# Kernel tuning notes

Hardware: AMD Instinct MI355X
Metric: run time of the kernel (lower is better)

## Reference

```python
import jax, jax.numpy as jnp
from jax import lax

D_MODEL = 1024
BATCH = 4
SEQ = 4096
DEPTH = 2
DEC_BATCH = 128
DEC_SEQ = 1
PAST_LEN = 8192

N_MIXERS = 2
HEAD_DIM = 64
RWKV_HEADS = D_MODEL // HEAD_DIM
DECAY_LORA = 64
AAA_LORA = 64
GATE_LORA = 128
N_MIX_VEC = 6
ATT_HEADS = D_MODEL // HEAD_DIM
KV_HEADS = 4
GROUP = ATT_HEADS // KV_HEADS
WINDOW = 128
ATT_BLOCK = 128
ROPE_DIM = HEAD_DIM // 4
ROPE_THETA = 500000.0
D_FF = 4 * D_MODEL
N_RWKV = (DEPTH + N_MIXERS - 1) // N_MIXERS
N_ATTN = DEPTH // N_MIXERS
NORM_EPS = 1e-6
LNX_EPS = 64e-5
N_ADA = 6


def rms_norm(x, g):
    xf = x.astype(jnp.float32)
    y = xf * lax.rsqrt(jnp.mean(xf * xf, axis=-1, keepdims=True) + NORM_EPS)
    return (y * g.astype(jnp.float32)).astype(x.dtype)


def ada_params(c, w, b):
    m = jax.nn.silu(c) @ w + b
    m = m.reshape(c.shape[0], N_ADA, 1, D_MODEL)
    return [m[:, i] for i in range(N_ADA)]


def pre_norm(x, g, shift, scale):
    return rms_norm(x, g) * (1 + scale) + shift


def rope_partial(x, pos):
    half = ROPE_DIM // 2
    inv_freq = ROPE_THETA ** (-jnp.arange(half, dtype=jnp.float32) / half)
    ang = pos.astype(jnp.float32)[:, None] * inv_freq[None, :]
    cos = jnp.cos(ang)[:, None, :]
    sin = jnp.sin(ang)[:, None, :]
    xf = x[..., :ROPE_DIM].astype(jnp.float32)
    x1, x2 = xf[..., :half], xf[..., half:]
    rot = jnp.concatenate([x1 * cos - x2 * sin, x2 * cos + x1 * sin], axis=-1).astype(x.dtype)
    return jnp.concatenate([rot, x[..., ROPE_DIM:]], axis=-1)


def sink_softmax(scores, sink):
    s = sink[:, :, None, None]
    m = jnp.maximum(jnp.max(scores, axis=-1, keepdims=True), s)
    p = jnp.exp(scores - m)
    return p / (jnp.sum(p, axis=-1, keepdims=True) + jnp.exp(s - m))


def sq_relu_mlp(h, w_up, w_down):
    return jnp.square(jax.nn.relu(h @ w_up)) @ w_down


def wkv7_step(state, inp):
    r_t, w_t, k_t, v_t, a_t, b_t = inp
    sa = jnp.einsum('bhij,bhj->bhi', state, a_t)
    state = (state * w_t[:, :, None, :] + sa[..., None] * b_t[:, :, None, :]
             + v_t[..., None] * k_t[:, :, None, :])
    y = jnp.einsum('bhij,bhj->bhi', state, r_t)
    return state, y


def rwkv7_time_mix(h, shift_prev, wkv_prev, mix, w_r, w_k, w_v, w_o, w0, w1, w2,
                   a0, a1, a2, g1, g2, k_k, k_a, r_k, lnx_g, lnx_b):
    B, S, D = h.shape
    H, N = RWKV_HEADS, HEAD_DIM
    f32 = jnp.float32
    prev = jnp.concatenate([shift_prev[:, None, :].astype(h.dtype), h[:, :-1]], axis=1)
    xx = prev - h
    xr, xw, xk, xv, xa, xg = [h + xx * mix[i] for i in range(N_MIX_VEC)]
    r = xr @ w_r
    k = xk @ w_k
    v = xv @ w_v
    w = -jax.nn.softplus(-(w0 + jnp.tanh(xw @ w1) @ w2)) - 0.5
    a = jax.nn.sigmoid(a0 + (xa @ a1) @ a2)
    g = jax.nn.sigmoid(xg @ g1) @ g2
    heads = lambda t: t.reshape(B, S, H, N).astype(f32)
    kk = heads(k * k_k)
    kk = kk / jnp.maximum(jnp.sqrt(jnp.sum(kk * kk, axis=-1, keepdims=True)), 1e-12)
    k = k * (1 + (a - 1) * k_a)
    r_h, k_h, v_h, a_h = heads(r), heads(k), heads(v), heads(a)
    decay = jnp.exp(-jnp.exp(heads(w)))
    seq_first = lambda t: jnp.moveaxis(t, 1, 0)
    xs = tuple(seq_first(t) for t in (r_h, decay, k_h, v_h, -kk, kk * a_h))
    state, y = lax.scan(wkv7_step, wkv_prev.astype(f32), xs)
    y = jnp.moveaxis(y, 0, 1)
    mu = jnp.mean(y, axis=-1, keepdims=True)
    var = jnp.mean(jnp.square(y - mu), axis=-1, keepdims=True)
    y = ((y - mu) * lax.rsqrt(var + LNX_EPS) * lnx_g.astype(f32).reshape(H, N)
         + lnx_b.astype(f32).reshape(H, N))
    bonus = jnp.sum(r_h * k_h * r_k.astype(f32), axis=-1, keepdims=True) * v_h
    out = ((y + bonus).reshape(B, S, D).astype(h.dtype) * g) @ w_o
    return out, h[:, -1], state.astype(wkv_prev.dtype)


def qkv_proj(h, w_qkv, b_qkv, pos):
    B, S, _ = h.shape
    qkv = h @ w_qkv + b_qkv
    nq, nk = ATT_HEADS * HEAD_DIM, KV_HEADS * HEAD_DIM
    q = qkv[..., :nq].reshape(B, S, ATT_HEADS, HEAD_DIM)
    k = qkv[..., nq:nq + nk].reshape(B, S, KV_HEADS, HEAD_DIM)
    v = qkv[..., nq + nk:].reshape(B, S, KV_HEADS, HEAD_DIM)
    return rope_partial(q, pos), rope_partial(k, pos), v


def swa_prompt(h, w_qkv, b_qkv, w_o, sink):
    B, S, _ = h.shape
    pos = jnp.arange(S, dtype=jnp.int32)
    q, k, v = qkv_proj(h, w_qkv, b_qkv, pos)
    nb = S // ATT_BLOCK
    qb = q.reshape(B, nb, ATT_BLOCK, KV_HEADS, GROUP, HEAD_DIM)
    kb = k.reshape(B, nb, ATT_BLOCK, KV_HEADS, HEAD_DIM)
    vb = v.reshape(B, nb, ATT_BLOCK, KV_HEADS, HEAD_DIM)

    def with_prev(t):
        prev = jnp.concatenate([jnp.zeros_like(t[:, :1]), t[:, :-1]], axis=1)
        return jnp.concatenate([prev, t], axis=2)

    kw, vw = with_prev(kb), with_prev(vb)
    scores = jnp.einsum('bnqkgd,bnskd->bnkgqs', qb, kw,
                        preferred_element_type=jnp.float32) * (HEAD_DIM ** -0.5)
    blk = jnp.arange(nb, dtype=jnp.int32)[:, None, None]
    qpos = blk * ATT_BLOCK + jnp.arange(ATT_BLOCK, dtype=jnp.int32)[None, :, None]
    kpos = (blk - 1) * ATT_BLOCK + jnp.arange(2 * ATT_BLOCK, dtype=jnp.int32)[None, None, :]
    mask = (kpos <= qpos) & (kpos >= qpos - WINDOW) & (kpos >= 0)
    scores = jnp.where(mask[None, :, None, None], scores, -jnp.inf)
    probs = sink_softmax(scores, sink.astype(jnp.float32).reshape(KV_HEADS, GROUP)).astype(h.dtype)
    o = jnp.einsum('bnkgqs,bnskd->bnqkgd', probs, vw).reshape(B, S, ATT_HEADS * HEAD_DIM)
    w_keep = min(WINDOW, S)
    return o @ w_o, k[:, S - w_keep:], v[:, S - w_keep:]


def swa_sample(h, k_buf, v_buf, w_qkv, b_qkv, w_o, sink):
    B, S, _ = h.shape
    W = k_buf.shape[1]
    qpos = PAST_LEN + jnp.arange(S, dtype=jnp.int32)
    q, k, v = qkv_proj(h, w_qkv, b_qkv, qpos)
    k_all = jnp.concatenate([k_buf.astype(k.dtype), k], axis=1)
    v_all = jnp.concatenate([v_buf.astype(v.dtype), v], axis=1)
    kpos = jnp.concatenate([PAST_LEN - W + jnp.arange(W, dtype=jnp.int32), qpos])
    mask = (kpos[None, :] <= qpos[:, None]) & (kpos[None, :] >= qpos[:, None] - WINDOW)
    qg = q.reshape(B, S, KV_HEADS, GROUP, HEAD_DIM)
    scores = jnp.einsum('bqkgd,bskd->bkgqs', qg, k_all,
                        preferred_element_type=jnp.float32) * (HEAD_DIM ** -0.5)
    scores = jnp.where(mask, scores, -jnp.inf)
    probs = sink_softmax(scores, sink.astype(jnp.float32).reshape(KV_HEADS, GROUP)).astype(h.dtype)
    o = jnp.einsum('bkgqs,bskd->bqkgd', probs, v_all).reshape(B, S, ATT_HEADS * HEAD_DIM)
    return o @ w_o, k_all[:, S:], v_all[:, S:]


def setup_inputs(seed: int = 0) -> dict:
    key = jax.random.key(seed)
    ks = iter(jax.random.split(key, 64))
    f32 = jnp.float32

    def nrm(shape, scale):
        return jax.random.normal(next(ks), shape, f32) * scale

    def uni(shape, lo, hi):
        return jax.random.uniform(next(ks), shape, f32, lo, hi)

    D, H, N = D_MODEL, RWKV_HEADS, HEAD_DIM
    w_buf = min(WINDOW, PAST_LEN)
    qkv_out = (ATT_HEADS + 2 * KV_HEADS) * HEAD_DIM
    return {
        'x_prompt': nrm((BATCH, SEQ, D), 1.0),
        'x_sample': nrm((DEC_BATCH, DEC_SEQ, D), 1.0),
        'c_prompt': nrm((BATCH, D), 1.0),
        'c_sample': nrm((DEC_BATCH, D), 1.0),
        'state_wkv': nrm((N_RWKV, DEC_BATCH, H, N, N), 0.3),
        'state_shift': nrm((N_RWKV, DEC_BATCH, D), 1.0),
        'cache_k': nrm((N_ATTN, DEC_BATCH, w_buf, KV_HEADS, HEAD_DIM), 1.0),
        'cache_v': nrm((N_ATTN, DEC_BATCH, w_buf, KV_HEADS, HEAD_DIM), 1.0),
        'norm1_g': 1.0 + nrm((DEPTH, D), 0.05),
        'norm2_g': 1.0 + nrm((DEPTH, D), 0.05),
        'ada_w': nrm((DEPTH, D, N_ADA * D), 0.5 * D ** -0.5),
        'ada_b': nrm((DEPTH, N_ADA * D), 0.02),
        'mlp_up': nrm((DEPTH, D, D_FF), D ** -0.5),
        'mlp_down': nrm((DEPTH, D_FF, D), D_FF ** -0.5),
        'final_g': 1.0 + nrm((D,), 0.05),
        'rw_mix': uni((N_RWKV, N_MIX_VEC, D), 0.0, 1.0),
        'rw_wr': nrm((N_RWKV, D, D), D ** -0.5),
        'rw_wk': nrm((N_RWKV, D, D), D ** -0.5),
        'rw_wv': nrm((N_RWKV, D, D), D ** -0.5),
        'rw_wo': nrm((N_RWKV, D, D), D ** -0.5),
        'rw_w0': uni((N_RWKV, D), -6.0, 1.0),
        'rw_w1': nrm((N_RWKV, D, DECAY_LORA), D ** -0.5),
        'rw_w2': nrm((N_RWKV, DECAY_LORA, D), 0.5 * DECAY_LORA ** -0.5),
        'rw_a0': nrm((N_RWKV, D), 0.5),
        'rw_a1': nrm((N_RWKV, D, AAA_LORA), D ** -0.5),
        'rw_a2': nrm((N_RWKV, AAA_LORA, D), 0.5 * AAA_LORA ** -0.5),
        'rw_g1': nrm((N_RWKV, D, GATE_LORA), D ** -0.5),
        'rw_g2': nrm((N_RWKV, GATE_LORA, D), GATE_LORA ** -0.5),
        'rw_kk': 0.85 + nrm((N_RWKV, D), 0.05),
        'rw_ka': 1.0 + nrm((N_RWKV, D), 0.05),
        'rw_rk': nrm((N_RWKV, H, N), 0.1),
        'rw_lnx_g': 1.0 + nrm((N_RWKV, D), 0.05),
        'rw_lnx_b': nrm((N_RWKV, D), 0.02),
        'at_wqkv': nrm((N_ATTN, D, qkv_out), D ** -0.5),
        'at_bqkv': nrm((N_ATTN, qkv_out), 0.02),
        'at_wo': nrm((N_ATTN, ATT_HEADS * HEAD_DIM, D), (ATT_HEADS * HEAD_DIM) ** -0.5),
        'at_sink': nrm((N_ATTN, ATT_HEADS), 1.0),
    }


def reference(x_prompt, x_sample, c_prompt, c_sample, state_wkv, state_shift, cache_k, cache_v,
              norm1_g, norm2_g, ada_w, ada_b, mlp_up, mlp_down, final_g,
              rw_mix, rw_wr, rw_wk, rw_wv, rw_wo, rw_w0, rw_w1, rw_w2, rw_a0, rw_a1, rw_a2,
              rw_g1, rw_g2, rw_kk, rw_ka, rw_rk, rw_lnx_g, rw_lnx_b,
              at_wqkv, at_bqkv, at_wo, at_sink):
    xp, xs = x_prompt, x_sample
    bp = xp.shape[0]
    wkv_p, wkv_s, sh_p, sh_s = [], [], [], []
    k_p, k_s, v_p, v_s = [], [], [], []
    for i in range(DEPTH):
        mp = ada_params(c_prompt, ada_w[i], ada_b[i])
        ms = ada_params(c_sample, ada_w[i], ada_b[i])
        hp = pre_norm(xp, norm1_g[i], mp[0], mp[1])
        hs = pre_norm(xs, norm1_g[i], ms[0], ms[1])
        j = i // N_MIXERS
        if i % N_MIXERS == 0:
            prm = (rw_mix[j], rw_wr[j], rw_wk[j], rw_wv[j], rw_wo[j], rw_w0[j], rw_w1[j], rw_w2[j],
                   rw_a0[j], rw_a1[j], rw_a2[j], rw_g1[j], rw_g2[j], rw_kk[j], rw_ka[j], rw_rk[j],
                   rw_lnx_g[j], rw_lnx_b[j])
            zero_shift = jnp.zeros((bp, D_MODEL), hp.dtype)
            zero_wkv = jnp.zeros((bp, RWKV_HEADS, HEAD_DIM, HEAD_DIM), hp.dtype)
            op, shift_new_p, wkv_new_p = rwkv7_time_mix(hp, zero_shift, zero_wkv, *prm)
            os_, shift_new_s, wkv_new_s = rwkv7_time_mix(hs, state_shift[j], state_wkv[j], *prm)
            sh_p.append(shift_new_p)
# ... rest of the reference not shown
```

## Files before the change

### kernel.hip

```cpp
#include <hip/hip_runtime.h>
#include <hip/hip_cooperative_groups.h>
#include <cstdio>
namespace cg = cooperative_groups;

typedef unsigned short u16;
typedef __attribute__((ext_vector_type(8))) short bf16x8;
typedef __attribute__((ext_vector_type(4))) float f32x4;

constexpr int NP = 16384, MROWS = 16512, MPAD = 16640;
constexpr int NTHR = 512;
constexpr size_t MEG = 1048576;
constexpr int LDH = 1088, LDU = 4160;

constexpr size_t O_Y = 0, O_WKVP = 16908288, O_WKVS = 17170432, O_SHP = 25559040, O_SHS = 25563136,
                 O_KP = 25694208, O_KS = 25825280, O_VP = 30019584, O_VS = 30150656;

constexpr size_t WT_WR = 0, WT_WK = WT_WR + 1024 * LDH, WT_WV = WT_WK + 1024 * LDH, WT_WO = WT_WV + 1024 * LDH,
                 WT_W1 = WT_WO + 1024 * LDH, WT_A1 = WT_W1 + 64 * LDH, WT_G1 = WT_A1 + 64 * LDH, WT_W2 = WT_G1 + 128 * LDH,
                 WT_A2 = WT_W2 + 65536, WT_G2 = WT_A2 + 65536, WT_UP0 = WT_G2 + 131072, WT_DN0 = WT_UP0 + 4096 * LDH,
                 WT_QKV = WT_DN0 + 1024 * LDU, WT_WO1 = WT_QKV + 1536 * LDH, WT_UP1 = WT_WO1 + 1024 * LDH,
                 WT_DN1 = WT_UP1 + 4096 * LDH, WT_END = WT_DN1 + 1024 * LDU;
constexpr size_t WS_WT = 0;
constexpr size_t WS_H = WS_WT + WT_END * 2;
constexpr size_t WS_ZR = WS_H + (size_t)MPAD * LDH * 2;
constexpr size_t WS_MOD = WS_ZR + (size_t)LDH * 2;
constexpr size_t WS_TAB = WS_MOD + (size_t)2 * 132 * 6144 * 4;
constexpr size_t WS_HS = WS_H + (size_t)MROWS * LDH * 2;
constexpr size_t WS_RK = WS_TAB + (size_t)4097 * 8 * 8;
constexpr size_t WS_BAR = WS_RK + (size_t)MPAD * 16 * 4;
constexpr size_t WS_S = WS_BAR + 16384;
constexpr size_t RSZ = (size_t)MROWS * 1024 * 2;
constexpr size_t S_ADAWT = WS_S, S_SILUC = S_ADAWT + (size_t)2 * 6144 * LDH * 2;
constexpr size_t S_R = WS_S, S_K = S_R + RSZ, S_V = S_K + RSZ, S_EW = S_V + RSZ, S_A = S_EW + RSZ,
                 S_WH = S_A + RSZ, S_AH = S_WH + (size_t)MPAD * 64 * 2, S_GH = S_AH + (size_t)MPAD * 64 * 2,
                 S_RW_END = S_GH + (size_t)MPAD * 128 * 2;
constexpr size_t S_UP = WS_S;
constexpr size_t S_Q = WS_S, S_O = S_Q + (size_t)MPAD * 1024 * 2, S_KB = S_O + (size_t)MPAD * LDH * 2,
                 S_VT = S_KB + (size_t)MPAD * 256 * 2;
constexpr size_t WS_END = S_RW_END;
static_assert(S_UP + (size_t)MPAD * LDU * 2 <= WS_END, "up fits");
static_assert(S_VT + (size_t)16 * 64 * 4096 * 2 <= WS_END, "attn fits");
static_assert(WS_END <= 282000000, "ws fits sum of inputs");

constexpr int LDS_ROW = 144;
constexpr int LDS_A_BYTES = 256 * LDS_ROW;
constexpr int LDS_B_BYTES = 128 * LDS_ROW;
constexpr int LDS_STAGE = LDS_A_BYTES + LDS_B_BYTES;
constexpr int LDS_BYTES = 115712;

struct Params {
  const float *x_prompt, *x_sample, *c_prompt, *c_sample, *state_wkv, *state_shift, *cache_k, *cache_v;
  const float *norm1_g, *norm2_g, *ada_w, *ada_b, *mlp_up, *mlp_down, *final_g;
  const float *rw_mix, *rw_wr, *rw_wk, *rw_wv, *rw_wo, *rw_w0, *rw_w1, *rw_w2, *rw_a0, *rw_a1, *rw_a2, *rw_g1, *rw_g2,
      *rw_kk, *rw_ka, *rw_rk, *rw_lnx_g, *rw_lnx_b;
  const float *at_wqkv, *at_bqkv, *at_wo, *at_sink;
  float* out;
  char* ws;
};

__device__ __forceinline__ u16 f2bf(float f) {
  unsigned u = __float_as_uint(f);
  u += 0x7fffu + ((u >> 16) & 1u);
  return (u16)(u >> 16);
}
__device__ __forceinline__ float bf2f(u16 h) { return __uint_as_float(((unsigned)h) << 16); }
__device__ __forceinline__ float bflo(unsigned w) { return __uint_as_float(w << 16); }
__device__ __forceinline__ float bfhi(unsigned w) { return __uint_as_float(w & 0xffff0000u); }
__device__ __forceinline__ unsigned pack2(float a, float b) {
  unsigned r;
  asm volatile("v_cvt_pk_bf16_f32 %0, %1, %2" : "=v"(r) : "v"(a), "v"(b));
  return r;
}
__device__ __forceinline__ uint2 pack4(f32x4 v) { return uint2{pack2(v[0], v[1]), pack2(v[2], v[3])}; }
__device__ __forceinline__ float h2f(u16 h) { return (float)__builtin_bit_cast(_Float16, h); }
__device__ __forceinline__ u16 f2h(float f) { return __builtin_bit_cast(u16, (_Float16)f); }
__device__ __forceinline__ float sigmoidf_(float x) { return 1.f / (1.f + __expf(-x)); }

template <int CTRL>
__device__ __forceinline__ float dppf(float x) {
  return __int_as_float(__builtin_amdgcn_update_dpp(0, __float_as_int(x), CTRL, 0xf, 0xf, true));
}
__device__ __forceinline__ float rowsum16(float x) {
  x += dppf<0xB1>(x);
  x += dppf<0x4E>(x);
  x += dppf<0x124>(x);
  x += dppf<0x128>(x);
  return x;
}
__device__ __forceinline__ float rowmax16(float x) {
  x = fmaxf(x, dppf<0xB1>(x));
  x = fmaxf(x, dppf<0x4E>(x));
  x = fmaxf(x, dppf<0x124>(x));
  x = fmaxf(x, dppf<0x128>(x));
  return x;
}
__device__ __forceinline__ float wavesum(float x) {
#pragma unroll
  for (int o = 32; o > 0; o >>= 1) x += __shfl_xor(x, o);
  return x;
}
__device__ __forceinline__ float wavemax(float x) {
#pragma unroll
  for (int o = 32; o > 0; o >>= 1) x = fmaxf(x, __shfl_xor(x, o));
  return x;
}
__device__ __forceinline__ int bidx_of(int row) { return row < NP ? (row >> 12) : (4 + row - NP); }

#define XB_TMO      128
#define XB_XCNT(j)  (256  + 64 * (j))
#define XB_XSUB(j)  (1280 + 64 * (j))
#define XB_XGEN(j)  (2304 + 64 * (j))
#define XB_TOP      3328
#define XB_TOPGEN   3392
#define XCD_BAR_WORDS 3456
#define XB_SPIN_CAP (1u << 22)
#define LAS __attribute__((address_space(3)))
__device__ __forceinline__ unsigned xb_ld(unsigned* p) { return __hip_atomic_load(p, __ATOMIC_RELAXED, __HIP_MEMORY_SCOPE_AGENT); }
__device__ __forceinline__ unsigned xb_add(unsigned* p, unsigned v) { return __hip_atomic_fetch_add(p, v, __ATOMIC_RELAXED, __HIP_MEMORY_SCOPE_AGENT); }
__device__ __forceinline__ unsigned xb_xcc_id() { return (unsigned)__builtin_amdgcn_s_getreg((3 << 11) | 20) & 0xFu; }
#define XB_SPIN(cond, bar) do { unsigned _sp = 0; while (cond) { __builtin_amdgcn_s_sleep(1); \
    if ((++_sp & 255u) == 0u) { if (xb_ld(&(bar)[XB_TMO])) break; if (_sp > XB_SPIN_CAP) { atomicAdd(&(bar)[XB_TMO], 1u); break; } } } } while (0)
struct XcdBarrier {
  unsigned* bar;
  unsigned x;
  volatile LAS unsigned* st;
};
__device__ __forceinline__ XcdBarrier xcd_barrier_post(unsigned* bar, volatile LAS unsigned* st) {
  XcdBarrier b;
  b.bar = bar;
  b.x = xb_xcc_id();
  b.st = st;
  if (threadIdx.x == 0) (void)xb_add(&bar[XB_XCNT(b.x)], 1u);
  return b;
}
__device__ __forceinline__ void xcd_barrier_complete(unsigned* bar, unsigned x, unsigned& nloc, unsigned& nx) {
  const unsigned G = gridDim.x * gridDim.y * gridDim.z;
  unsigned sum, cnt, mine, sp = 0u;
  for (;;) {
    sum = 0u; cnt = 0u; mine = 0u;
#pragma unroll
    for (unsigned j = 0; j < 16; ++j) {
      const unsigned c = xb_ld(&bar[XB_XCNT(j)]);
      sum += c;
      cnt += (c > 0u) ? 1u : 0u;
      mine = (j == x) ? c : mine;
    }
    if (sum == G) break;
    __builtin_amdgcn_s_sleep(1);
    if ((++sp & 255u) == 0u) {
      if (xb_ld(&bar[XB_TMO])) break;
      if (sp > XB_SPIN_CAP) { atomicAdd(&bar[XB_TMO], 1u); break; }
    }
  }
  nloc = mine > 0u ? mine : 1u;
  nx = cnt > 0u ? cnt : 1u;
}
__device__ __forceinline__ void xcd_barrier(const XcdBarrier& b) {
  asm volatile("s_waitcnt vmcnt(0)" ::: "memory");
  __syncthreads();
  if (threadIdx.x == 0) {
    unsigned* bar = b.bar;
    __builtin_amdgcn_s_waitcnt(0);
    unsigned nloc = b.st[0], nx = b.st[1];
    if (nloc == 0u) { xcd_barrier_complete(bar, b.x, nloc, nx); b.st[0] = nloc; b.st[1] = nx; }
    const unsigned old = xb_add(&bar[XB_XSUB(b.x)], 1u);
    const unsigned gen = old / nloc;
    if (old + 1u == (gen + 1u) * nloc) {
      __builtin_amdgcn_fence(__ATOMIC_RELEASE, "agent");
      asm volatile("s_waitcnt vmcnt(0)" ::: "memory");
      const unsigned og = xb_add(&bar[XB_TOP], 1u);
      const unsigned tg = og / nx;
      if (og + 1u == (tg + 1u) * nx) xb_add(&bar[XB_TOPGEN], 1u);
      else XB_SPIN(xb_ld(&bar[XB_TOPGEN]) == tg, bar);
      __builtin_amdgcn_fence(__ATOMIC_ACQUIRE, "agent");
      xb_add(&bar[XB_XGEN(b.x)], 1u);
      asm volatile("s_waitcnt vmcnt(0)" ::: "memory");
    } else {
      XB_SPIN(xb_ld(&bar[XB_XGEN(b.x)]) == gen, bar);
      __builtin_amdgcn_fence(__ATOMIC_ACQUIRE, "agent");
      asm volatile("s_waitcnt vmcnt(0)" ::: "memory");
    }
  }
  __syncthreads();
}

#define BAR_SYNC() do { asm volatile("s_waitcnt lgkmcnt(0)" ::: "memory"); __builtin_amdgcn_s_barrier(); asm volatile("" ::: "memory"); } while (0)

__device__ __forceinline__ unsigned mix2(unsigned h, unsigned p, float m0, float m1) {
  float h0 = bflo(h), h1 = bfhi(h), p0 = bflo(p), p1 = bfhi(p);
  return pack2(h0 + (p0 - h0) * m0, h1 + (p1 - h1) * m1);
}

template <bool MIX, class Epi>
__device__ __forceinline__ void gemm_tile(const u16* __restrict__ A, int lda, const float* __restrict__ mixv,
                                          const u16* __restrict__ Bt, int ldb, int N, int K, int m0, int n0, char* lds, Epi&& epi) {
  const int tid = threadIdx.x, lane = tid & 63, w = tid >> 6;
  const int nk = K >> 6;
  if (w >= 4) {
    const int pt = tid - 256, kc = pt & 7, pr = pt >> 3;
    const u16* Ab = A + (size_t)m0 * lda + (size_t)pr * lda + kc * 8;
    int poff[8];
#pragma unroll
    for (int i = 0; i < 8; ++i) {
      poff[i] = 0;
      if (MIX) {
        const int row = m0 + pr + 32 * i;
        const int prow = row < NP ? ((row & 4095) ? row - 1 : MPAD) : (row < MROWS ? row + 128 : MPAD);
        poff[i] = prow * LDH + kc * 8;
      }
    }
    bool bv[4];
    const u16* bp[4];
#pragma unroll
    for (int j = 0; j < 4; ++j) {
      const int n = n0 + pr + 32 * j;
      bv[j] = n < N;
      bp[j] = Bt + (size_t)(bv[j] ? n : 0) * ldb + kc * 8;
    }
    struct RSet {
      uint4 ra[8], rp[8], rb[4];
      float4 mx0, mx1;
    };
    RSet SA, SB;
    auto gload = [&](RSet& S, int kt) {
      const int ko = kt * 64;
#pragma unroll
      for (int i = 0; i < 8; ++i) {
        S.ra[i] = *(const uint4*)(Ab + (size_t)(32 * i) * lda + ko);
        if (MIX) S.rp[i] = *(const uint4*)(A + poff[i] + ko);
      }
      if (MIX) {
        S.mx0 = *(const float4*)(mixv + ko + kc * 8);
        S.mx1 = *(const float4*)(mixv + ko + kc * 8 + 4);
      }
#pragma unroll
      for (int j = 0; j < 4; ++j) {
        uint4 z = {0u, 0u, 0u, 0u};
        if (bv[j]) z = *(const uint4*)(bp[j] + ko);
        S.rb[j] = z;
      }
    };
    auto lstore = [&](RSet& S, int s) {
      char* base = lds + s * LDS_STAGE + pr * LDS_ROW + kc * 16;
#pragma unroll
      for (int i = 0; i < 8; ++i) {
        uint4 v = S.ra[i];
        if (MIX) {
          v.x = mix2(S.ra[i].x, S.rp[i].x, S.mx0.x, S.mx0.y);
          v.y = mix2(S.ra[i].y, S.rp[i].y, S.mx0.z, S.mx0.w);
          v.z = mix2(S.ra[i].z, S.rp[i].z, S.mx1.x, S.mx1.y);
          v.w = mix2(S.ra[i].w, S.rp[i].w, S.mx1.z, S.mx1.w);
        }
        *(uint4*)(base + (32 * i) * LDS_ROW) = v;
      }
#pragma unroll
      for (int j = 0; j < 4; ++j) *(uint4*)(base + LDS_A_BYTES + (32 * j) * LDS_ROW) = S.rb[j];
    };
    if constexpr (!MIX) {
      gload(SB, 0);
      if (nk > 1) gload(SA, 1);
      lstore(SB, 0);
      if (nk > 2) gload(SB, 2);
      BAR_SYNC();
#pragma unroll 1
      for (int kt = 0; kt < nk; kt += 2) {
        if (kt + 1 < nk) {
          lstore(SA, 1);
          if (kt + 3 < nk) gload(SA, kt + 3);
        }
        BAR_SYNC();
        if (kt + 1 < nk) {
          if (kt + 2 < nk) {
            lstore(SB, 0);
            if (kt + 4 < nk) gload(SB, kt + 4);
          }
          BAR_SYNC();
        }
      }
    } else {
      gload(SA, 0);
      lstore(SA, 0);
      if (nk > 1) gload(SA, 1);
      BAR_SYNC();
#pragma unroll 1
      for (int kt = 0; kt < nk; ++kt) {
        if (kt + 1 < nk) {
          lstore(SA, (kt + 1) & 1);
          if (kt + 2 < nk) gload(SA, kt + 2);
        }
        BAR_SYNC();
      }
    }
  } else {
    const int wm = w >> 1, wn = w & 1, lr = lane & 15, lg = lane >> 4;
    f32x4 acc[8][4];
#pragma unroll
    for (int i = 0; i < 8; ++i)
#pragma unroll
      for (int j = 0; j < 4; ++j) acc[i][j] = f32x4{0.f, 0.f, 0.f, 0.f};
    BAR_SYNC();
#pragma unroll 1
    for (int kt = 0; kt < nk; ++kt) {
      const char* sa = lds + (kt & 1) * LDS_STAGE + (wm * 128 + lr) * LDS_ROW + lg * 16;
      const char* sb = lds + (kt & 1) * LDS_STAGE + LDS_A_BYTES + (wn * 64 + lr) * LDS_ROW + lg * 16;
      bf16x8 bq[2][4], aq[3];
#pragma unroll
      for (int ni = 0; ni < 4; ++ni) bq[0][ni] = *(const bf16x8*)(sb + ni * 16 * LDS_ROW);
      aq[0] = *(const bf16x8*)(sa);
      aq[1] = *(const bf16x8*)(sa + 16 * LDS_ROW);
#pragma unroll
      for (int ni = 0; ni < 4; ++ni) bq[1][ni] = *(const bf16x8*)(sb + ni * 16 * LDS_ROW + 64);
#pragma unroll
      for (int st = 0; st < 16; ++st) {
        if (st + 2 < 16) aq[(st + 2) % 3] = *(const bf16x8*)(sa + ((st + 2) & 7) * 16 * LDS_ROW + ((st + 2) >> 3) * 64);
#pragma unroll
        for (int ni = 0; ni < 4; ++ni)
          acc[st & 7][ni] = __builtin_amdgcn_mfma_f32_16x16x32_bf16(bq[st >> 3][ni], aq[st % 3], acc[st & 7][ni], 0, 0, 0);
        __builtin_amdgcn_sched_barrier(0);
      }
      BAR_SYNC();
    }
    epi(acc, wm, wn, lr, lg);
  }
}

#define EPI_FOREACH(acc, ...)                                    \
  _Pragma("unroll") for (int mi = 0; mi < 8; ++mi) {             \
    const int row = m0 + wm * 128 + mi * 16 + lr;                \
    _Pragma("unroll") for (int ni = 0; ni < 4; ++ni) {           \
      const int col0 = n0 + wn * 64 + ni * 16 + lg * 4;          \
      const f32x4 v = acc[mi][ni];                               \
      __VA_ARGS__                                                \
    }                                                            \
    __builtin_amdgcn_sched_barrier(0);                           \
  }
#define EPI_ARGS f32x4(&acc)[8][4], int wm, int wn, int lr, int lg

__device__ __forceinline__ void conv_job(const float* __restrict__ src, u16* __restrict__ dst, int K, int N, int ldk, float* tl, int rot) {
  const int tid = threadIdx.x;
  const int tn = N >> 6, nt = (K >> 6) * tn;
  const int G = gridDim.x;
  int start = ((int)blockIdx.x + G - (rot % G)) % G;
  for (int t = start; t < nt; t += G) {
    const int k0 = (t / tn) << 6, n0 = (t % tn) << 6;
#pragma unroll
    for (int i = 0; i < 8; ++i) {
      int e = tid + 512 * i;
      tl[(e >> 6) * 65 + (e & 63)] = src[(size_t)(k0 + (e >> 6)) * N + n0 + (e & 63)];
    }
    __syncthreads();
    const int n = tid >> 3, kc = tid & 7;
    float f[8];
#pragma unroll
    for (int j = 0; j < 8; ++j) f[j] = tl[(kc * 8 + j) * 65 + n];
    uint4 v;
    v.x = pack2(f[0], f[1]);
    v.y = pack2(f[2], f[3]);
    v.z = pack2(f[4], f[5]);
    v.w = pack2(f[6], f[7]);
    *(uint4*)(dst + (size_t)(n0 + n) * ldk + k0 + kc * 8) = v;
    __syncthreads();
  }
}

__device__ __forceinline__ void phase0(const Params& p, char* lds) {
  float* tl = (float*)lds;
  u16* wt = (u16*)(p.ws + WS_WT);
  u16* adawt = (u16*)(p.ws + S_ADAWT);
  int rot = 0;
#define CJ(SRC, DST, K, N)            \
  conv_job(SRC, DST, K, N, ((K) == 1024 ? LDH : (K) == 4096 ? LDU : (K)), tl, rot);  \
  rot += ((K) >> 6) * ((N) >> 6);
  CJ(p.ada_w, adawt, 1024, 6144)
  CJ(p.ada_w + (size_t)1024 * 6144, adawt + (size_t)6144 * LDH, 1024, 6144)
  CJ(p.rw_wr, wt + WT_WR, 1024, 1024)
  CJ(p.rw_wk, wt + WT_WK, 1024, 1024)
  CJ(p.rw_wv, wt + WT_WV, 1024, 1024)
  CJ(p.rw_wo, wt + WT_WO, 1024, 1024)
  CJ(p.rw_w1, wt + WT_W1, 1024, 64)
  CJ(p.rw_a1, wt + WT_A1, 1024, 64)
  CJ(p.rw_g1, wt + WT_G1, 1024, 128)
  CJ(p.rw_w2, wt + WT_W2, 64, 1024)
  CJ(p.rw_a2, wt + WT_A2, 64, 1024)
  CJ(p.rw_g2, wt + WT_G2, 128, 1024)
  CJ(p.mlp_up, wt + WT_UP0, 1024, 4096)
  CJ(p.mlp_down, wt + WT_DN0, 4096, 1024)
  CJ(p.at_wqkv, wt + WT_QKV, 1024, 1536)
  CJ(p.at_wo, wt + WT_WO1, 1024, 1024)
  CJ(p.mlp_up + (size_t)4 * MEG, wt + WT_UP1, 1024, 4096)
  CJ(p.mlp_down + (size_t)4 * MEG, wt + WT_DN1, 4096, 1024)
#undef CJ
  const int gtid = blockIdx.x * NTHR + threadIdx.x, gsz = gridDim.x * NTHR;
  u16* siluc = (u16*)(p.ws + S_SILUC);
  for (int i = gtid; i < 256 * 1024; i += gsz) {
    int row = i >> 10, col = i & 1023;
    float c = 0.f;
    if (row < 4) c = p.c_prompt[row * 1024 + col];
    else if (row < 132) c = p.c_sample[(row - 4) * 1024 + col];
    siluc[i] = f2bf(c * sigmoidf_(c));
  }
  u16* hs = (u16*)(p.ws + WS_HS);
  for (int i = gtid; i < 128 * 1024; i += gsz) hs[(size_t)(i >> 10) * LDH + (i & 1023)] = f2bf(p.state_shift[i]);
  u16* zr = (u16*)(p.ws + WS_ZR);
  for (int i = gtid; i < LDH; i += gsz) zr[i] = 0;
  float2* tab = (float2*)(p.ws + WS_TAB);
  for (int i = gtid; i < 4097 * 8; i += gsz) {
    int pi = i >> 3, f = i & 7;
    float pos = pi < 4096 ? (float)pi : 8192.f;
    float inv = f == 0 ? 1.0f : f == 1 ? 0.1939227432012558f : f == 2 ? 0.03760603070259094f : f == 3 ? 0.007292664609849453f
              : f == 4 ? 0.0014142135623842478f : f == 5 ? 0.00027424818836152554f : f == 6 ? 5.318296098266728e-05f
              : 1.0313386155758053e-05f;
    float ang = pos * inv;
    double t = (double)ang * 0.15915494309189535;
    t -= rint(t);
    float fr = (float)t;
    tab[i] = make_float2(__builtin_amdgcn_cosf(fr), __builtin_amdgcn_sinf(fr));
  }
}

__device__ __forceinline__ void phase_ada(const Params& p, char* lds) {
  const u16* siluc = (const u16*)(p.ws + S_SILUC);
  const u16* adawt = (const u16*)(p.ws + S_ADAWT);
  float* mod = (float*)(p.ws + WS_MOD);
  for (int t = blockIdx.x; t < 96; t += gridDim.x) {
    const int layer = t / 48, nt = t % 48;
    const int m0 = 0, n0 = nt * 128;
    const float* bias = p.ada_b + layer * 6144;
    float* mo = mod + (size_t)layer * 132 * 6144;
    gemm_tile<false>(siluc, 1024, nullptr, adawt + (size_t)layer * 6144 * LDH, LDH, 6144, 1024, m0, n0, lds, [&](EPI_ARGS) {
      EPI_FOREACH(acc, if (row < 132) {
        const float4 b4 = *(const float4*)(bias + col0);
        *(float4*)(mo + (size_t)row * 6144 + col0) = make_float4(v[0] + b4.x, v[1] + b4.y, v[2] + b4.z, v[3] + b4.w);
      })
    });
  }
}

__device__ __forceinline__ void phase_norm(const Params& p, int layer, int which, bool from_input, bool shift_out) {
  const int lane = threadIdx.x & 63, w = threadIdx.x >> 6;
  const float* mod = (const float*)(p.ws + WS_MOD);
  u16* H = (u16*)(p.ws + WS_H);
  const float* g = (which ? p.norm2_g : p.norm1_g) + layer * 1024;
  const int nw = gridDim.x * 8;
  for (int row = blockIdx.x * 8 + w; row < MROWS; row += nw) {
    const float* xr = from_input ? (row < NP ? p.x_prompt + (size_t)row * 1024 : p.x_sample + (size_t)(row - NP) * 1024)
                                 : p.out + (size_t)row * 1024;
    float4 x[4];
    float ss = 0.f;
#pragma unroll
    for (int i = 0; i < 4; ++i) {
      x[i] = *(const float4*)(xr + lane * 4 + 256 * i);
      ss += x[i].x * x[i].x + x[i].y * x[i].y + x[i].z * x[i].z + x[i].w * x[i].w;
    }
    ss = wavesum(ss);
    const float rs = rsqrtf(ss * (1.f / 1024.f) + 1e-6f);
    const int bi = bidx_of(row);
    const float* mb = mod + ((size_t)layer * 132 + bi) * 6144;
    const float* sh = mb + (which ? 3 : 0) * 1024;
    const float* sc = mb + (which ? 4 : 1) * 1024;
    const bool so = shift_out && (row >= NP || (row & 4095) == 4095);
    float* sop = row >= NP ? p.out + O_SHS + (size_t)(row - NP) * 1024 : p.out + O_SHP + (size_t)(row >> 12) * 1024;
#pragma unroll
    for (int i = 0; i < 4; ++i) {
      const int c = lane * 4 + 256 * i;
      float4 gg = *(const float4*)(g + c), s4 = *(const float4*)(sh + c), c4 = *(const float4*)(sc + c);
      float4 h;
      h.x = x[i].x * rs * gg.x * (1.f + c4.x) + s4.x;
      h.y = x[i].y * rs * gg.y * (1.f + c4.y) + s4.y;
      h.z = x[i].z * rs * gg.z * (1.f + c4.z) + s4.z;
      h.w = x[i].w * rs * gg.w * (1.f + c4.w) + s4.w;
      uint2 pk;
      pk.x = pack2(h.x, h.y);
      pk.y = pack2(h.z, h.w);
      *(uint2*)(H + (size_t)row * LDH + c) = pk;
      if (so) *(float4*)(sop + c) = h;
      if (from_input && row >= NP) *(float4*)(p.out + (size_t)row * 1024 + c) = x[i];
// ... 204 lines not shown
        };
        auto ldstep = [&](const float* slot) {
          SV r;
          r.a = *(const float4*)(slot + cgp * 4);
          r.w = *(const float4*)(slot + 64 + cgp * 4);
          r.b = *(const float4*)(slot + 128 + cgp * 4);
          r.k = *(const float4*)(slot + 192 + cgp * 4);
          r.wr = *(const float4*)(slot + 256 + cgp * 4);
          r.v = slot[320 + rl];
          r.bk = *(const float2*)(slot + 336);
          return r;
        };
        SV cur = ldstep(bufp);
#pragma unroll
        for (int tk = 0; tk < 16; ++tk) {
          SV nxt = cur;
          if (tk + 1 < 16) nxt = ldstep(bufp + (tk + 1) * RING_TS);
          float sa = s0 * cur.a.x + s1 * cur.a.y + s2 * cur.a.z + s3 * cur.a.w;
          float yw = s0 * cur.wr.x + s1 * cur.wr.y + s2 * cur.wr.z + s3 * cur.wr.w;
          const float t0 = s0 * cur.w.x + cur.v * cur.k.x;
          const float t1 = s1 * cur.w.y + cur.v * cur.k.y;
          const float t2 = s2 * cur.w.z + cur.v * cur.k.z;
          const float t3 = s3 * cur.w.w + cur.v * cur.k.w;
          sa = rowsum16(sa);
          yw = rowsum16(yw);
          s0 = t0 + sa * cur.b.x;
          s1 = t1 + sa * cur.b.y;
          s2 = t2 + sa * cur.b.z;
          s3 = t3 + sa * cur.b.w;
          const float y = yw + sa * cur.bk.x + cur.v * cur.bk.y;
          if (cgp == 0) yb[tk * 16 + rl] = y;
          cur = nxt;
        }
        BAR_SYNC();
      }
      {
        const float yv = ybuf[(255 & 1) * 256 + tid];
        Y[(rowbase + (size_t)255 * 16 + rl) * LDH + h * 64 + qr * 16 + cgp] = f2bf(yv);
      }
      float* wo = p.out + O_WKVP + (((size_t)(b * 16 + h) * 64) + qr * 16 + rl) * 64 + cgp * 4;
      *(float4*)wo = make_float4(s0, s1, s2, s3);
    }
  }
  float* sl = (float*)lds;
  for (int chain = blockIdx.x; chain < 2048; chain += gridDim.x) {
    const int b = chain >> 4, h = chain & 15;
    const size_t row = (size_t)NP + b;
    __syncthreads();
    if (w == 0) {
      const int ch = h * 64 + lane;
      const size_t off = row * 1024 + ch;
      const float rf = bf2f(R[off]), kf = bf2f(Kk[off]), vf = bf2f(V[off]), af = bf2f(Aa[off]), ef = h2f(EW[off]);
      const float kkr = kf * p.rw_kk[ch];
      const float ss = wavesum(kkr * kkr);
      const float inv = 1.f / fmaxf(sqrtf(ss), 1e-12f);
      const float kp = kf * (1.f + (af - 1.f) * p.rw_ka[ch]);
      const float rks = wavesum(rf * kp * p.rw_rk[ch]);
      sl[lane] = -kkr * inv;
      sl[64 + lane] = __expf(-ef);
      sl[128 + lane] = kkr * inv * af;
      sl[192 + lane] = kp;
      sl[256 + lane] = rf;
      sl[320 + lane] = vf;
      if (lane == 0) RK[row * 16 + h] = rks;
    }
    __syncthreads();
    const int i = tid >> 3, c8 = tid & 7;
    const float* sp = p.state_wkv + (((size_t)(b * 16 + h) * 64) + i) * 64 + c8 * 8;
    float4 sA = *(const float4*)sp, sB = *(const float4*)(sp + 4);
    float s[8] = {sA.x, sA.y, sA.z, sA.w, sB.x, sB.y, sB.z, sB.w};
    float sa = 0.f;
#pragma unroll
    for (int j = 0; j < 8; ++j) sa += s[j] * sl[c8 * 8 + j];
    sa += __shfl_xor(sa, 1);
    sa += __shfl_xor(sa, 2);
    sa += __shfl_xor(sa, 4);
    const float vv = sl[320 + i];
    float y = 0.f;
#pragma unroll
    for (int j = 0; j < 8; ++j) {
      const int cj = c8 * 8 + j;
      s[j] = s[j] * sl[64 + cj] + sa * sl[128 + cj] + vv * sl[192 + cj];
      y += s[j] * sl[256 + cj];
    }
    y += __shfl_xor(y, 1);
    y += __shfl_xor(y, 2);
    y += __shfl_xor(y, 4);
    float* wo = p.out + O_WKVS + (((size_t)(b * 16 + h) * 64) + i) * 64 + c8 * 8;
    *(float4*)wo = make_float4(s[0], s[1], s[2], s[3]);
    *(float4*)(wo + 4) = make_float4(s[4], s[5], s[6], s[7]);
    if (c8 == 0) Y[row * LDH + h * 64 + i] = f2bf(y);
  }
}

__device__ __forceinline__ void phase_gate(const Params& p, char* lds) {
  const u16* wt = (const u16*)(p.ws + WS_WT);
  const u16* GH = (const u16*)(p.ws + S_GH);
  const u16* V = (const u16*)(p.ws + S_V);
  const float* RK = (const float*)(p.ws + WS_RK);
  u16* Y = (u16*)(p.ws + WS_H);
  for (int t = blockIdx.x; t < 65 * 8; t += gridDim.x) {
    const int mt = t >> 3, nt = t & 7;
    const int m0 = mt * 256, n0 = nt * 128;
    gemm_tile<false>(GH, 128, nullptr, wt + WT_G2, 128, 1024, 128, m0, n0, lds, [&](EPI_ARGS) {
      const int hh = (n0 + wn * 64) >> 6;
#pragma unroll
      for (int mi = 0; mi < 8; ++mi) {
        const int row = m0 + wm * 128 + mi * 16 + lr;
        const int rowc = row < MROWS ? row : MROWS - 1;
        float yv[4][4];
        float sum = 0.f;
#pragma unroll
        for (int ni = 0; ni < 4; ++ni) {
          const uint2 yy = *(const uint2*)(Y + (size_t)rowc * LDH + hh * 64 + ni * 16 + lg * 4);
          yv[ni][0] = bflo(yy.x); yv[ni][1] = bfhi(yy.x); yv[ni][2] = bflo(yy.y); yv[ni][3] = bfhi(yy.y);
          sum += yv[ni][0] + yv[ni][1] + yv[ni][2] + yv[ni][3];
        }
        sum += __shfl_xor(sum, 16);
        sum += __shfl_xor(sum, 32);
        const float mu = sum * (1.f / 64.f);
        float vs = 0.f;
#pragma unroll
        for (int ni = 0; ni < 4; ++ni)
#pragma unroll
          for (int q = 0; q < 4; ++q) {
            const float d = yv[ni][q] - mu;
            vs += d * d;
          }
        vs += __shfl_xor(vs, 16);
        vs += __shfl_xor(vs, 32);
        const float rstd = rsqrtf(vs * (1.f / 64.f) + 64e-5f);
        const float rk = RK[(size_t)rowc * 16 + hh];
#pragma unroll
        for (int ni = 0; ni < 4; ++ni) {
          const int col0 = hh * 64 + ni * 16 + lg * 4;
          const uint2 vv = *(const uint2*)(V + (size_t)rowc * 1024 + col0);
          const float vf[4] = {bflo(vv.x), bfhi(vv.x), bflo(vv.y), bfhi(vv.y)};
          const float4 g4 = *(const float4*)(p.rw_lnx_g + col0), b4 = *(const float4*)(p.rw_lnx_b + col0);
          const float gg[4] = {g4.x, g4.y, g4.z, g4.w}, bb[4] = {b4.x, b4.y, b4.z, b4.w};
          f32x4 o;
#pragma unroll
          for (int q = 0; q < 4; ++q) o[q] = ((yv[ni][q] - mu) * rstd * gg[q] + bb[q] + rk * vf[q]) * acc[mi][ni][q];
          if (row < MROWS) *(uint2*)(Y + (size_t)row * LDH + col0) = pack4(o);
        }
        __builtin_amdgcn_sched_barrier(0);
      }
    });
  }
}

__device__ __forceinline__ void phase_oproj(const Params& p, char* lds, const u16* A, int K, const u16* Bt, int layer, int gidx, bool first) {
  const int ldab = K == 1024 ? LDH : LDU;
  const float* mod = (const float*)(p.ws + WS_MOD);
  for (int u = blockIdx.x; u < 576; u += gridDim.x) {
    const bool split = u >= 512;
    const int s = u - 512;
    const int m0 = split ? NP : (u >> 3) * 256, n0 = (split ? (s & 7) : (u & 7)) * 128;
    const int klen = split ? (K >> 3) : K, kbeg = split ? (s >> 3) * klen : 0;
    gemm_tile<false>(A + kbeg, ldab, nullptr, Bt + kbeg, ldab, 1024, klen, m0, n0, lds, [&](EPI_ARGS) {
      EPI_FOREACH(acc, if (row < MROWS) {
        const float4 gt = *(const float4*)(mod + ((size_t)layer * 132 + bidx_of(row)) * 6144 + gidx * 1024 + col0);
        float* xp = p.out + (size_t)row * 1024 + col0;
        if (split) {
          unsafeAtomicAdd(xp + 0, gt.x * v[0]);
          unsafeAtomicAdd(xp + 1, gt.y * v[1]);
          unsafeAtomicAdd(xp + 2, gt.z * v[2]);
          unsafeAtomicAdd(xp + 3, gt.w * v[3]);
        } else {
          const float* xi = first ? p.x_prompt + (size_t)row * 1024 + col0 : xp;
          const float4 xo = *(const float4*)xi;
          *(float4*)xp = make_float4(xo.x + gt.x * v[0], xo.y + gt.y * v[1], xo.z + gt.z * v[2], xo.w + gt.w * v[3]);
        }
      })
    });
  }
}

__device__ __forceinline__ void phase_up(const Params& p, char* lds, const u16* Bt) {
  const u16* H = (const u16*)(p.ws + WS_H);
  u16* UP = (u16*)(p.ws + S_UP);
  for (int t = blockIdx.x; t < 65 * 32; t += gridDim.x) {
    const int mt = t >> 5, nt = t & 31;
    const int m0 = mt * 256, n0 = nt * 128;
    gemm_tile<false>(H, LDH, nullptr, Bt, LDH, 4096, 1024, m0, n0, lds, [&](EPI_ARGS) {
      EPI_FOREACH(acc, if (row < MROWS) {
        f32x4 o;
        _Pragma("unroll") for (int q = 0; q < 4; ++q) {
          const float rl = fmaxf(v[q], 0.f);
          o[q] = rl * rl;
        }
        *(uint2*)(UP + (size_t)row * LDU + col0) = pack4(o);
      })
    });
  }
}

__device__ __forceinline__ void phase_qkv(const Params& p, char* lds) {
  const u16* H = (const u16*)(p.ws + WS_H);
  const u16* wt = (const u16*)(p.ws + WS_WT);
  const float* tab = (const float*)(p.ws + WS_TAB);
  u16* Qb = (u16*)(p.ws + S_Q);
  u16* Kb = (u16*)(p.ws + S_KB);
  u16* Vt = (u16*)(p.ws + S_VT);
  for (int t = blockIdx.x; t < 65 * 12; t += gridDim.x) {
    const int mt = t / 12, nt = t % 12;
    const int m0 = mt * 256, n0 = nt * 128;
    gemm_tile<false>(H, LDH, nullptr, wt + WT_QKV, LDH, 1536, 1024, m0, n0, lds, [&](EPI_ARGS) {
      const int hc0 = n0 + wn * 64;
#pragma unroll
      for (int mi = 0; mi < 8; ++mi) {
        const int row = m0 + wm * 128 + mi * 16 + lr;
        const bool valid = row < MROWS;
        const bool isp = row < NP;
        const int pos = row & 4095;
        const int bq = isp ? (row >> 12) : (row - NP);
        const int posidx = isp ? pos : 4096;
#pragma unroll
        for (int ni = 0; ni < 4; ++ni) {
          const int col0 = hc0 + ni * 16 + lg * 4;
          const float4 b4 = *(const float4*)(p.at_bqkv + col0);
          f32x4 v = acc[mi][ni];
          v[0] += b4.x; v[1] += b4.y; v[2] += b4.z; v[3] += b4.w;
          if (ni == 0 && hc0 < 1280) {
            const float* tp = tab + (size_t)posidx * 16 + (lg & 1) * 8;
            const float4 t0 = *(const float4*)tp, t1 = *(const float4*)(tp + 4);
            const float cs[4] = {t0.x, t0.z, t1.x, t1.z}, sn[4] = {t0.y, t0.w, t1.y, t1.w};
#pragma unroll
            for (int q = 0; q < 4; ++q) {
              const float pv = __shfl_xor(v[q], 32);
              v[q] = (lg < 2) ? (v[q] * cs[q] - pv * sn[q]) : (v[q] * cs[q] + pv * sn[q]);
            }
          }
          if (valid) {
            if (hc0 < 1024) {
              *(uint2*)(Qb + (size_t)row * 1024 + col0) = pack4(v);
            } else if (hc0 < 1280) {
              const int c2 = col0 - 1024;
              *(uint2*)(Kb + (size_t)row * 256 + c2) = pack4(v);
              if (isp) {
                if (pos >= 3968) *(float4*)(p.out + O_KP + ((size_t)(bq * 128 + pos - 3968)) * 256 + c2) = make_float4(v[0], v[1], v[2], v[3]);
              } else {
                *(float4*)(p.out + O_KS + ((size_t)(bq * 128 + 127)) * 256 + c2) = make_float4(v[0], v[1], v[2], v[3]);
              }
            } else {
              const int c3 = col0 - 1280;
              if (isp) {
                u16* vp = Vt + ((size_t)(bq * 4 + (c3 >> 6)) * 64 + (c3 & 63)) * 4096 + pos;
#pragma unroll
                for (int q = 0; q < 4; ++q) vp[(size_t)q * 4096] = f2bf(v[q]);
                if (pos >= 3968) *(float4*)(p.out + O_VP + ((size_t)(bq * 128 + pos - 3968)) * 256 + c3) = make_float4(v[0], v[1], v[2], v[3]);
              } else {
                *(float4*)(p.out + O_VS + ((size_t)(bq * 128 + 127)) * 256 + c3) = make_float4(v[0], v[1], v[2], v[3]);
              }
            }
          }
        }
        __builtin_amdgcn_sched_barrier(0);
      }
    });
  }
}

constexpr int AT_KS = 0, AT_VS = 36864, AT_PS = 36864 + 35840, AT_PW = 5376;

__device__ __forceinline__ void phase_attn(const Params& p, char* lds) {
  const int tid = threadIdx.x, lane = tid & 63, w = tid >> 6, lr = lane & 15, lg = lane >> 4;
  const u16* Qb = (const u16*)(p.ws + S_Q);
  const u16* Kb = (const u16*)(p.ws + S_KB);
  const u16* Vt = (const u16*)(p.ws + S_VT);
  u16* O = (u16*)(p.ws + S_O);
  char* Ks = lds + AT_KS;
  char* Vs = lds + AT_VS;
  char* Ps = lds + AT_PS + w * AT_PW;
  for (int u = blockIdx.x; u < 512; u += gridDim.x) {
    const int b = u >> 7, n = (u >> 2) & 31, kvh = u & 3;
    __syncthreads();
#pragma unroll
    for (int i = 0; i < 4; ++i) {
      const int c = tid + 512 * i;
      {
        const int key = c >> 3, kc = c & 7;
        const int pos = n * 128 - 128 + key;
        uint4 v = {0u, 0u, 0u, 0u};
        if (pos >= 0) v = *(const uint4*)(Kb + ((size_t)b * 4096 + pos) * 256 + kvh * 64 + kc * 8);
        *(uint4*)(Ks + key * 144 + kc * 16) = v;
      }
      {
        const int d = c >> 5, kc = c & 31;
        const int pos0 = n * 128 - 128 + kc * 8;
        uint4 v = {0u, 0u, 0u, 0u};
        if (pos0 >= 0) v = *(const uint4*)(Vt + ((size_t)(b * 4 + kvh) * 64 + d) * 4096 + pos0);
        *(uint4*)(Vs + d * 560 + kc * 16) = v;
      }
    }
    if (tid < 192) {
      const int d = tid / 3, c = tid % 3;
      *(uint4*)(Vs + d * 560 + 512 + c * 16) = uint4{0u, 0u, 0u, 0u};
    }
    {
      const int prow = lane >> 2, pc = 144 + (lane & 3) * 4;
      *(uint2*)(Ps + prow * 336 + pc * 2) = uint2{0u, 0u};
    }
    __syncthreads();
    const int g = w >> 1, hf = w & 1;
    const int qh = kvh * 4 + g;
    const float sink = p.at_sink[qh];
#pragma unroll 1
    for (int i = 0; i < 4; ++i) {
      const int q0 = hf * 64 + i * 16;
      const size_t tok = (size_t)b * 4096 + n * 128 + q0 + lr;
      const bf16x8 qf0 = *(const bf16x8*)(Qb + tok * 1024 + qh * 64 + lg * 8);
      const bf16x8 qf1 = *(const bf16x8*)(Qb + tok * 1024 + qh * 64 + 32 + lg * 8);
      f32x4 s[9];
#pragma unroll
      for (int j = 0; j < 9; ++j) {
        const char* kp = Ks + (q0 + j * 16 + lr) * 144 + lg * 16;
        const bf16x8 k0 = *(const bf16x8*)kp;
        const bf16x8 k1 = *(const bf16x8*)(kp + 64);
        f32x4 z = {0.f, 0.f, 0.f, 0.f};
        z = __builtin_amdgcn_mfma_f32_16x16x32_bf16(qf0, k0, z, 0, 0, 0);
        z = __builtin_amdgcn_mfma_f32_16x16x32_bf16(qf1, k1, z, 0, 0, 0);
        s[j] = z;
      }
      float mx[4], sum[4];
#pragma unroll
      for (int r = 0; r < 4; ++r) {
        const int ql = lg * 4 + r;
        float m = sink;
#pragma unroll
        for (int j = 0; j < 9; ++j) {
          float v = s[j][r] * 0.125f;
          bool ok = true;
          if (j == 0) ok = (lr >= ql);
          if (j == 8) ok = (lr <= ql);
          if (n == 0 && (q0 + j * 16 + lr) < 128) ok = false;
          v = ok ? v : -INFINITY;
          s[j][r] = v;
// ... 188 lines not shown
```

Baseline: 2.545 ms.

## Add 256x256 GEMM tile with register-staged double buffering for up and o-proj

Adds a new GEMM routine that computes 256x256 output tiles with 8 waves (2x4), each wave owning a 128x64 sub-tile. Global loads for the next K step are staged in registers while the current LDS stage is consumed. The MLP up-projection and output-projection phases switch to this tile, halving the tile count and doubling operand reuse per block. The split-K tail is retiled to 16 K slices. LDS grows to hold two 256-row stages, and register pressure rises from the extra staged loads, which may reduce occupancy.

Result: faster. 2.483 ms (-2.4%).

```diff
diff --git a/kernel.hip b/kernel.hip
--- a/kernel.hip
+++ b/kernel.hip
@@ -46,7 +46,7 @@
 constexpr int LDS_A_BYTES = 256 * LDS_ROW;
 constexpr int LDS_B_BYTES = 128 * LDS_ROW;
 constexpr int LDS_STAGE = LDS_A_BYTES + LDS_B_BYTES;
-constexpr int LDS_BYTES = 115712;
+constexpr int LDS_BYTES = 147456;
 
 struct Params {
   const float *x_prompt, *x_sample, *c_prompt, *c_sample, *state_wkv, *state_shift, *cache_k, *cache_v;
@@ -322,6 +322,74 @@
     }
     epi(acc, wm, wn, lr, lg);
   }
+}
+
+constexpr int LDS_STAGE2 = 2 * LDS_A_BYTES;
+template <class Epi>
+__device__ __forceinline__ void gemm_tile256(const u16* __restrict__ A, int lda, const u16* __restrict__ Bt, int ldb, int K, int m0,
+                                             int n0, char* lds, Epi&& epi) {
+  int tid = threadIdx.x;
+  asm volatile("" : "+v"(tid));
+  const int lane = tid & 63, w = __builtin_amdgcn_readfirstlane(tid >> 6);
+  const int wm = w >> 2, wn = w & 3, lr = lane & 15, lg = lane >> 4;
+  const int kc = tid & 7, r0 = tid >> 3;
+  const int nk = K >> 6;
+  const u16* Ab = A + (size_t)(m0 + r0) * lda + kc * 8;
+  const u16* Bb = Bt + (size_t)(n0 + r0) * ldb + kc * 8;
+  struct LSet {
+    uint4 ra[4], rb[4];
+  };
+  LSet S;
+  auto gload = [&](LSet& R, int kt) {
+    const int ko = kt * 64;
+#pragma unroll
+    for (int i = 0; i < 4; ++i) {
+      R.ra[i] = *(const uint4*)(Ab + (size_t)(64 * i) * lda + ko);
+      R.rb[i] = *(const uint4*)(Bb + (size_t)(64 * i) * ldb + ko);
+    }
+  };
+  auto lstore = [&](LSet& R, int s) {
+    char* base = lds + s * LDS_STAGE2 + r0 * LDS_ROW + kc * 16;
+#pragma unroll
+    for (int i = 0; i < 4; ++i) {
+      *(uint4*)(base + (64 * i) * LDS_ROW) = R.ra[i];
+      *(uint4*)(base + LDS_A_BYTES + (64 * i) * LDS_ROW) = R.rb[i];
+    }
+  };
+  f32x4 acc[8][4];
+#pragma unroll
+  for (int i = 0; i < 8; ++i)
+#pragma unroll
+    for (int j = 0; j < 4; ++j) acc[i][j] = f32x4{0.f, 0.f, 0.f, 0.f};
+  gload(S, 0);
+  lstore(S, 0);
+  BAR_SYNC();
+#pragma unroll 1
+  for (int kt = 0; kt < nk; ++kt) {
+    gload(S, kt + 1 < nk ? kt + 1 : kt);
+    const char* sa = lds + (kt & 1) * LDS_STAGE2 + (wm * 128 + lr) * LDS_ROW + lg * 16;
+    const char* sb = lds + (kt & 1) * LDS_STAGE2 + LDS_A_BYTES + (wn * 64 + lr) * LDS_ROW + lg * 16;
+    bf16x8 bq[4], aq[3];
+#pragma unroll
+    for (int ni = 0; ni < 4; ++ni) bq[ni] = *(const bf16x8*)(sb + ni * 16 * LDS_ROW);
+    aq[0] = *(const bf16x8*)(sa);
+    aq[1] = *(const bf16x8*)(sa + 16 * LDS_ROW);
+#pragma unroll
+    for (int st = 0; st < 16; ++st) {
+      if (st + 2 < 16) aq[(st + 2) % 3] = *(const bf16x8*)(sa + ((st + 2) & 7) * 16 * LDS_ROW + ((st + 2) >> 3) * 64);
+#pragma unroll
+      for (int ni = 0; ni < 4; ++ni)
+        acc[st & 7][ni] = __builtin_amdgcn_mfma_f32_16x16x32_bf16(bq[ni], aq[st % 3], acc[st & 7][ni], 0, 0, 0);
+      if (st == 7) {
+#pragma unroll
+        for (int ni = 0; ni < 4; ++ni) bq[ni] = *(const bf16x8*)(sb + ni * 16 * LDS_ROW + 64);
+      }
+      __builtin_amdgcn_sched_barrier(0);
+    }
+    lstore(S, (kt + 1) & 1);
+    BAR_SYNC();
+  }
+  epi(acc, wm, wn, lr, lg);
 }
 
 #define EPI_FOREACH(acc, ...)                                    \
@@ -832,12 +900,12 @@
 __device__ __forceinline__ void phase_oproj(const Params& p, char* lds, const u16* A, int K, const u16* Bt, int layer, int gidx, bool first) {
   const int ldab = K == 1024 ? LDH : LDU;
   const float* mod = (const float*)(p.ws + WS_MOD);
-  for (int u = blockIdx.x; u < 576; u += gridDim.x) {
-    const bool split = u >= 512;
-    const int s = u - 512;
-    const int m0 = split ? NP : (u >> 3) * 256, n0 = (split ? (s & 7) : (u & 7)) * 128;
-    const int klen = split ? (K >> 3) : K, kbeg = split ? (s >> 3) * klen : 0;
-    gemm_tile<false>(A + kbeg, ldab, nullptr, Bt + kbeg, ldab, 1024, klen, m0, n0, lds, [&](EPI_ARGS) {
+  for (int u = blockIdx.x; u < 320; u += gridDim.x) {
+    const bool split = u >= 256;
+    const int s = u - 256;
+    const int m0 = split ? NP : (u >> 2) * 256, n0 = (split ? (s & 3) : (u & 3)) * 256;
+    const int klen = split ? (K >> 4) : K, kbeg = split ? (s >> 2) * klen : 0;
+    gemm_tile256(A + kbeg, ldab, Bt + kbeg, ldab, klen, m0, n0, lds, [&](EPI_ARGS) {
       EPI_FOREACH(acc, if (row < MROWS) {
         const float4 gt = *(const float4*)(mod + ((size_t)layer * 132 + bidx_of(row)) * 6144 + gidx * 1024 + col0);
         float* xp = p.out + (size_t)row * 1024 + col0;
@@ -859,10 +927,10 @@
 __device__ __forceinline__ void phase_up(const Params& p, char* lds, const u16* Bt) {
   const u16* H = (const u16*)(p.ws + WS_H);
   u16* UP = (u16*)(p.ws + S_UP);
-  for (int t = blockIdx.x; t < 65 * 32; t += gridDim.x) {
-    const int mt = t >> 5, nt = t & 31;
-    const int m0 = mt * 256, n0 = nt * 128;
-    gemm_tile<false>(H, LDH, nullptr, Bt, LDH, 4096, 1024, m0, n0, lds, [&](EPI_ARGS) {
+  for (int t = blockIdx.x; t < 65 * 16; t += gridDim.x) {
+    const int mt = t >> 4, nt = t & 15;
+    const int m0 = mt * 256, n0 = nt * 256;
+    gemm_tile256(H, LDH, Bt, LDH, 1024, m0, n0, lds, [&](EPI_ARGS) {
       EPI_FOREACH(acc, if (row < MROWS) {
         f32x4 o;
         _Pragma("unroll") for (int q = 0; q < 4; ++q) {
```
